# Kernel tuning notes

Hardware: AMD Instinct MI355X
Metric: run time of the kernel (lower is better)

The kernel has to match this reference:

```python
import math
import jax, jax.numpy as jnp
from jax import lax
import numpy as np

D_MODEL = 1024
BATCH = 4
SEQ = 4096
DEPTH = 2

GRID_W = 64
CTX_LEN = 256
N_MOD = 9
D_FF = 2816
EPS = 1e-6
ROPE_BASE = 10000.0
RET_WIDTH = D_MODEL // 2
RET_HEADS = 4
RET_HEAD_DIM = RET_WIDTH // RET_HEADS
RET_CHUNK = 128
S5_WIDTH = D_MODEL - RET_WIDTH
S5_GROUP = 16
S5_GROUPS = S5_WIDTH // S5_GROUP
S5_STATE = 64
S5_DT_MIN = 0.001
S5_DT_MAX = 0.1
AB_IN_WIDTH = 4 * RET_WIDTH + S5_WIDTH
NA_HEADS = 16
NA_HEAD_DIM = D_MODEL // NA_HEADS
NA_KH_MAX = 8
NA_KW = 16
NA_QBLOCK_W = 16
NA_KSPAN_W = 2 * NA_KW
NEG_INF = -1e30


def rms_norm(x, g):
    xf = x.astype(jnp.float32)
    y = xf * lax.rsqrt(jnp.mean(xf * xf, axis=-1, keepdims=True) + EPS)
    return (y * g.astype(jnp.float32)).astype(x.dtype)


def modulate(x, g, shift, scale):
    return rms_norm(x, g) * (1 + scale) + shift


def swiglu(h, w1, w2):
    a, b = jnp.split(h @ w1, 2, axis=-1)
    return (jax.nn.silu(a) * b) @ w2


def axial_rope(x, row, col):
    dh = x.shape[-1]
    half = dh // 2
    quarter = half // 2
    inv = ROPE_BASE ** (-jnp.arange(0, half, 2, dtype=jnp.float32) / half)

    def rot(xp, pos):
        ang = pos.astype(jnp.float32)[:, None] * inv[None, :]
        cos = jnp.cos(ang)[None, :, None, :].astype(x.dtype)
        sin = jnp.sin(ang)[None, :, None, :].astype(x.dtype)
        x1, x2 = xp[..., :quarter], xp[..., quarter:]
        return jnp.concatenate([x1 * cos - x2 * sin, x2 * cos + x1 * sin], axis=-1)

    return jnp.concatenate([rot(x[..., :half], row), rot(x[..., half:], col)], axis=-1)


def retention_scan(q, k, v, log_gamma, s0):
    B, H, L, dk = q.shape
    dv = v.shape[-1]
    C = RET_CHUNK
    N = L // C
    qc = q.reshape(B, H, N, C, dk)
    kc = k.reshape(B, H, N, C, dk)
    vc = v.reshape(B, H, N, C, dv)
    pos = jnp.arange(C, dtype=jnp.float32)
    lg = log_gamma[:, None]
    diff = pos[:, None] - pos[None, :]
    dmask = jnp.where(diff >= 0, jnp.exp(lg[:, :, None] * jnp.maximum(diff, 0.0)), 0.0)
    inner = jnp.einsum('bhnid,bhnjd->bhnij', qc, kc) * dmask[None, :, None]
    o_inner = jnp.einsum('bhnij,bhnje->bhnie', inner, vc)
    k_w = jnp.exp(lg * (C - 1 - pos))
    kv = jnp.einsum('bhnjd,bhnje->nbhde', kc * k_w[None, :, None, :, None], vc)
    chunk_decay = jnp.exp(log_gamma * C)[None, :, None, None]

    def step(s, kv_n):
        return chunk_decay * s + kv_n, s

    s_final, s_prev = lax.scan(step, s0, kv)
    q_w = jnp.exp(lg * (pos + 1.0))
    o_cross = jnp.einsum('bhnid,nbhde->bhnie', qc * q_w[None, :, None, :, None], s_prev)
    return (o_inner + o_cross).reshape(B, H, L, dv), s_final


def retention_mixer(q_l, k_l, v_l, g_l, q_c, k_c, v_c, g_c, decay_logit, row, col, need_ctx):
    def heads(t):
        return t.reshape(t.shape[0], t.shape[1], RET_HEADS, RET_HEAD_DIM)

    def tr(t):
        return jnp.swapaxes(t, 1, 2).astype(jnp.float32)

    kscale = RET_HEAD_DIM ** -0.5
    ql = tr(axial_rope(heads(q_l), row, col))
    kl = tr(axial_rope(heads(k_l), row, col) * kscale)
    vl = tr(heads(v_l))
    qc = tr(heads(q_c))
    kc = tr(heads(k_c) * kscale)
    vc = tr(heads(v_c))
    log_gamma = jax.nn.log_sigmoid(decay_logit.astype(jnp.float32))
    s0 = jnp.zeros((q_l.shape[0], RET_HEADS, RET_HEAD_DIM, RET_HEAD_DIM), jnp.float32)

    def flip(t):
        return jnp.flip(t, axis=2)

    oc_f, sc_f = retention_scan(qc, kc, vc, log_gamma[0], s0)
    oc_b, sc_b = retention_scan(flip(qc), flip(kc), flip(vc), log_gamma[1], s0)
    ol_f, _ = retention_scan(ql, kl, vl, log_gamma[0], sc_f)
    ol_b, _ = retention_scan(flip(ql), flip(kl), flip(vl), log_gamma[1], sc_b)

    def finish(o, g):
        o = o * lax.rsqrt(jnp.mean(o * o, axis=-1, keepdims=True) + EPS)
        Bo, Ho, Lo, do = o.shape
        o = jnp.swapaxes(o, 1, 2).reshape(Bo, Lo, Ho * do)
        return (o * jax.nn.silu(g.astype(jnp.float32))).astype(g.dtype)

    y_l = finish(ol_f + flip(ol_b), g_l)
    y_c = finish(oc_f + flip(oc_b), g_c) if need_ctx else None
    return y_l, y_c


def _ssm_combine(e1, e2):
    a1, b1 = e1
    a2, b2 = e2
    return a1 * a2, a2 * b1 + b2


def ssm_scan(lam_bar, bu):
    a = jnp.broadcast_to(lam_bar, bu.shape)
    _, xs = lax.associative_scan(_ssm_combine, (a, bu), axis=1)
    return xs


def s5_mixer(u_lat, u_ctx, lam_re, lam_im, log_dt, b_re, b_im, c_re, c_im, d_skip, glu_w, glu_b, need_ctx):
    B, L, _ = u_lat.shape
    Lc = u_ctx.shape[1]
    ul = u_lat.astype(jnp.float32).reshape(B, L, S5_GROUPS, S5_GROUP)
    uc = u_ctx.astype(jnp.float32).reshape(B, Lc, S5_GROUPS, S5_GROUP)
    dsk = d_skip.astype(jnp.float32).reshape(S5_GROUPS, S5_GROUP)
    ys_l = dsk * ul
    ys_c = dsk * uc
    for direction in range(2):
        lam = lax.complex(jnp.minimum(lam_re[direction].astype(jnp.float32), -1e-4),
                          lam_im[direction].astype(jnp.float32))
        dt = jnp.exp(log_dt[direction].astype(jnp.float32))[:, None]
        lam_bar = jnp.exp(lam * dt)
        b_bar = ((lam_bar - 1.0) / lam)[..., None] * lax.complex(
            b_re[direction].astype(jnp.float32), b_im[direction].astype(jnp.float32))
        c_mat = lax.complex(c_re[direction].astype(jnp.float32), c_im[direction].astype(jnp.float32))
        if direction == 0:
            order = lambda t: t
        else:
            order = lambda t: jnp.flip(t, axis=1)
        bu_c = jnp.einsum('gpk,blgk->blgp', b_bar, order(uc).astype(jnp.complex64))
        x_c = ssm_scan(lam_bar, bu_c)
        bu_l = jnp.einsum('gpk,blgk->blgp', b_bar, order(ul).astype(jnp.complex64))
        bu_l = bu_l.at[:, 0].add(lam_bar * x_c[:, -1])
        x_l = ssm_scan(lam_bar, bu_l)
        ys_l = ys_l + order(jnp.einsum('gkp,blgp->blgk', c_mat, x_l).real)
        if need_ctx:
            ys_c = ys_c + order(jnp.einsum('gkp,blgp->blgk', c_mat, x_c).real)

    def glu(y, Ly):
        y = jax.nn.gelu(y.reshape(B, Ly, S5_WIDTH))
        y = y * jax.nn.sigmoid(y @ glu_w.astype(jnp.float32) + glu_b.astype(jnp.float32))
        return y.astype(u_lat.dtype)

    y_l = glu(ys_l, L)
    y_c = glu(ys_c, Lc) if need_ctx else None
    return y_l, y_c


def ab_mixer(h_lat, h_ctx, w_in, w_out, decay_logit, lam_re, lam_im, log_dt, b_re, b_im,
             c_re, c_im, d_skip, glu_w, glu_b, row, col, need_ctx):
    cuts = [RET_WIDTH, 2 * RET_WIDTH, 3 * RET_WIDTH, 4 * RET_WIDTH]
    ql, kl, vl, gl, ul = jnp.split(h_lat @ w_in, cuts, axis=-1)
    qc, kc, vc, gc, uc = jnp.split(h_ctx @ w_in, cuts, axis=-1)
    r_l, r_c = retention_mixer(ql, kl, vl, gl, qc, kc, vc, gc, decay_logit, row, col, need_ctx)
    s_l, s_c = s5_mixer(ul, uc, lam_re, lam_im, log_dt, b_re, b_im, c_re, c_im, d_skip, glu_w, glu_b, need_ctx)
    y_l = jnp.concatenate([r_l, s_l], axis=-1) @ w_out
    y_c = (jnp.concatenate([r_c, s_c], axis=-1) @ w_out) if need_ctx else None
    return y_l, y_c


def na_mixer(h_lat, h_ctx, w_qkv, w_o, rpb, need_ctx):
    B, S, _ = h_lat.shape
    rows = S // GRID_W
    kh = min(NA_KH_MAX, rows)
    H, dh = NA_HEADS, NA_HEAD_DIM
    scale = dh ** -0.5
    q, k, v = jnp.split(h_lat @ w_qkv, 3, axis=-1)
    qc, kc, vc = jnp.split(h_ctx @ w_qkv, 3, axis=-1)
    q_g = q.reshape(B, rows, GRID_W, H, dh) * scale
    k_g = k.reshape(B, rows, GRID_W, H, dh)
    v_g = v.reshape(B, rows, GRID_W, H, dh)
    k_c = kc.reshape(B, -1, H, dh)
    v_c = vc.reshape(B, -1, H, dh)
    n_cb = GRID_W // NA_QBLOCK_W
    row_start = jnp.clip(jnp.arange(rows) - kh // 2, 0, rows - kh)
    qcol = np.arange(GRID_W).reshape(n_cb, NA_QBLOCK_W)
    kcol0 = np.clip(np.arange(n_cb) * NA_QBLOCK_W - NA_KW // 2, 0, GRID_W - NA_KSPAN_W)
    kcol = kcol0[:, None] + np.arange(NA_KSPAN_W)
    wstart = np.clip(qcol - NA_KW // 2, 0, GRID_W - NA_KW)
    kc3 = kcol[:, None, :]
    col_valid = jnp.asarray((kc3 >= wstart[..., None]) & (kc3 < wstart[..., None] + NA_KW))
    col_rel = np.clip(kc3 - qcol[..., None], -(NA_KW - 1), NA_KW - 1) + NA_KW - 1
    bias_cols = rpb.astype(jnp.float32)[:, :, col_rel]
    n_loc = kh * NA_KSPAN_W

    def row_block(args):
        r, r0, q_r = args
        k_rows = lax.dynamic_slice_in_dim(k_g, r0, kh, axis=1)
        v_rows = lax.dynamic_slice_in_dim(v_g, r0, kh, axis=1)
        k_blk = k_rows[:, :, kcol]
        v_blk = v_rows[:, :, kcol]
        qb = q_r.reshape(B, n_cb, NA_QBLOCK_W, H, dh)
        s_loc = jnp.einsum('bjqhd,bijlhd->bhjqil', qb, k_blk).astype(jnp.float32)
        rel_r = r0 + jnp.arange(kh) - r + NA_KH_MAX - 1
        bias = jnp.moveaxis(bias_cols[:, rel_r], 1, 3)
        s_loc = jnp.where(col_valid[:, :, None, :], s_loc + bias, NEG_INF)
        s_ctx = jnp.einsum('bjqhd,bkhd->bhjqk', qb, k_c).astype(jnp.float32)
        s = jnp.concatenate([s_loc.reshape(B, H, n_cb, NA_QBLOCK_W, n_loc), s_ctx], axis=-1)
        p = jax.nn.softmax(s, axis=-1).astype(v_g.dtype)
        p_loc = p[..., :n_loc].reshape(B, H, n_cb, NA_QBLOCK_W, kh, NA_KSPAN_W)
        p_ctx = p[..., n_loc:]
        o = (jnp.einsum('bhjqil,bijlhd->bjqhd', p_loc, v_blk)
             + jnp.einsum('bhjqk,bkhd->bjqhd', p_ctx, v_c))
        return o.reshape(B, GRID_W, H * dh)

    o = lax.map(row_block, (jnp.arange(rows), row_start, jnp.moveaxis(q_g, 1, 0)))
    y_l = jnp.moveaxis(o, 0, 1).reshape(B, S, H * dh) @ w_o
    y_c = None
    if need_ctx:
        q_cc = qc.reshape(B, -1, H, dh) * scale
        s = jnp.einsum('bqhd,bkhd->bhqk', q_cc, k_c).astype(jnp.float32)
# ... rest of the reference not shown
```

## Files before the change

kernel.hip:

```cpp
#include <hip/hip_runtime.h>
#include <hip/hip_cooperative_groups.h>
#include <cstdio>
#include <cstdint>
namespace cg = cooperative_groups;

constexpr int DM = 1024, NB = 4, SEQ = 4096, CTXL = 256, FF = 2816, NMOD = 9;
constexpr int ML = NB * SEQ, MC = NB * CTXL, MT = ML + MC;
constexpr int MODW = NMOD * DM;
constexpr float EPS = 1e-6f;

namespace pg8 {
#define PG8_LAS __attribute__((address_space(3)))
typedef unsigned short bf16_t;
typedef short bf16x8 __attribute__((ext_vector_type(8)));
typedef float f32x4 __attribute__((ext_vector_type(4)));
typedef unsigned u32x4 __attribute__((ext_vector_type(4)));
constexpr int BM = 256, BK = 64, HALF = 128, HTB = HALF * BK * 2  , STAGE_BYTES = 8 * HTB, NXCD = 8, WGM = 8;

__host__ __device__ __forceinline__ int lds_byte(int r, int c) { const int st = (r >> 4) * 2 + (c >> 5), rr = r & 15, cc = c & 31, ob = rr * 64 + cc * 2; return st * 1024 + (ob ^ (((ob >> 9) & 1) << 5)); }
__host__ __device__ __forceinline__ void stage_rc(int b, int& R, int& C) { const int st = b / 1024, sb = b % 1024, swz = sb ^ (((sb >> 9) & 1) << 5); R = (st >> 1) * 16 + swz / 64; C = (st & 1) * 32 + (swz % 64) / 2; }
__host__ __device__ __forceinline__ int perm32(int rho) { const int n = rho >> 4, i = rho & 15; return 8 * (i >> 2) + 4 * n + (i & 3); }

struct Unit { int pm, pn, k0, nt, split; };
struct Gemm { const bf16_t* A; const bf16_t* Bt; int M, N, K; };
// ... 256 lines not shown
            PG8_WAIT_V(6); PG8_BAR; PG8_MMA(1, 1, At, B1); PG8_BAR;
            PG8_LDB(B0, 1, 0); PG8_SCHED; PG8_LDA(At, 1, 0); PG8_STAGE(PG8_SA(0, 1), a2 + hstep, voffA);
            PG8_WAIT_L(8); PG8_BAR; PG8_WAIT_L(0); PG8_MMA(0, 0, At, B0); PG8_BAR; PG8_SCHED;
            PG8_LDB(B1, 1, 1); PG8_STAGE(PG8_SB(1, 0), b3, voffB);
            PG8_BAR; PG8_WAIT_L(0); PG8_MMA(0, 1, At, B1); PG8_BAR;
            PG8_LDA(At, 1, 1); PG8_STAGE(PG8_SA(1, 0), a3, voffA);
            PG8_BAR; PG8_WAIT_L(0); PG8_MMA(1, 0, At, B0); PG8_BAR; PG8_SCHED;
            PG8_STAGE(PG8_SB(1, 1), b3 + hstep, voffB);
            PG8_WAIT_V(6); PG8_BAR; PG8_MMA(1, 1, At, B1); PG8_BAR;
            }
        }
        if constexpr (ALIGN_EPI) { if (wr == 0) PG8_BAR; }
        if constexpr (!Epi::AFTER_DRAIN) { E(acc, cur, wr, wc, fr, fq); S.done(cur); }
        if (!has_next) break;
#pragma unroll
        for (int a = 0; a < 2; ++a)
#pragma unroll
            for (int b = 0; b < 2; ++b)
#pragma unroll
                for (int m = 0; m < 4; ++m)
#pragma unroll
                    for (int n = 0; n < 2; ++n) acc[a][b][m][n] = (f32x4){0.f, 0.f, 0.f, 0.f};
        cur = nxt; cA = nA; cB = nB; ++ui;
        if constexpr (ALIGN_EPI) { if (wr == 1) PG8_BAR; }
    }
    PG8_WAIT_V(0);
    if constexpr (!ALIGN_EPI) { if (wr == 0) PG8_BAR; }
    PG8_BAR;
    if constexpr (Epi::AFTER_DRAIN) { E.fused(acc, cur, wr, wc, fr, fq, lds, wid, lane); S.done(cur); }
#undef PG8_SA
#undef PG8_SB
#undef PG8_STAGE
#undef PG8_LDA
#undef PG8_LDB
#undef PG8_MMA
#undef PG8_WAIT_V
#undef PG8_WAIT_L
#undef PG8_BAR
#undef PG8_SCHED
}
}

#define LAS __attribute__((address_space(3)))
typedef unsigned short bf16;
typedef unsigned v4u __attribute__((ext_vector_type(4)));
typedef unsigned v2u __attribute__((ext_vector_type(2)));
typedef float f32x4 __attribute__((ext_vector_type(4)));
typedef float f32x2 __attribute__((ext_vector_type(2)));
typedef short bf16x8 __attribute__((ext_vector_type(8)));
typedef short s16x4 __attribute__((ext_vector_type(4)));

constexpr size_t MiB = 1u << 20;
constexpr size_t WS_MOD   = 1 * MiB;
constexpr size_t WS_ROPE  = WS_MOD + 512 * 1024;
constexpr size_t WS_LB    = WS_ROPE + 64 * 1024;
constexpr size_t WS_LBT   = WS_LB + 64 * 1024;
constexpr size_t WS_BBR   = WS_LBT + 64 * 1024;
constexpr size_t WS_BBI   = WS_BBR + 256 * 1024;
constexpr size_t WS_CM    = WS_BBI + 256 * 1024;
static_assert(WS_CM + 256 * 1024 <= 4 * MiB, "param block");
constexpr size_t WS_W1    = 4 * MiB;
constexpr size_t WS_W2    = 48 * MiB;
constexpr size_t WS_WIN   = 70 * MiB;
constexpr size_t WS_WOUT  = 75 * MiB;
constexpr size_t WS_GLU   = 77 * MiB;
constexpr size_t WS_WQKV  = 78 * MiB;
constexpr size_t WS_WO    = 84 * MiB;
constexpr size_t WS_HCTX  = 86 * MiB;
constexpr size_t WS_XN    = 90 * MiB;
constexpr size_t WS_R     = 124 * MiB;
constexpr size_t WS_HID   = WS_R;
constexpr size_t WS_QKVG  = WS_R;
constexpr size_t WS_U     = WS_R + 68 * MiB;
constexpr size_t WS_KVS   = WS_R + 85 * MiB;
constexpr size_t WS_SF    = WS_R + 119 * MiB;
constexpr size_t WS_YS    = WS_R + 128 * MiB;
constexpr size_t WS_QK    = WS_R;
constexpr size_t WS_VT    = WS_R + 68 * MiB;
constexpr size_t WS_PARTF = WS_R + 96 * MiB;
constexpr size_t WS_PARTM = WS_R;
constexpr size_t WS_END   = WS_R + 145 * MiB;

constexpr size_t WS_BAR = 0;
constexpr int BARLDS_OFF = 131072 + 320;
constexpr int NWAVES = 8, NTHREADS = 512;
constexpr int LDS_BYTES = 147456;

struct Args {
    const float* in[26]; float* out; unsigned char* ws; int probe; int pad;
};
typedef const __attribute__((address_space(4))) Args* KArgs;
__device__ __forceinline__ KArgs kargs() { KArgs p = (KArgs)__builtin_amdgcn_kernarg_segment_ptr(); asm volatile("" : "+s"(p)); return p; }
enum { I_X = 0, I_C, I_CTX, I_CCTX, I_WMOD, I_BMOD, I_NORMG, I_W1, I_W2, I_WIN, I_WOUT, I_DECAY, I_LAMRE, I_LAMIM, I_LOGDT, I_BRE, I_BIM, I_CRE, I_CIM,
       I_S5D, I_GLUW, I_GLUB, I_WQKV, I_WO, I_RPB, I_FINALG };

__device__ __forceinline__ unsigned f2bf(float f) { unsigned u = __builtin_bit_cast(unsigned, f); return (u + 0x7fffu + ((u >> 16) & 1u)) >> 16; }
__device__ __forceinline__ unsigned pk2(float lo, float hi) { return f2bf(lo) | (f2bf(hi) << 16); }
__device__ __forceinline__ float bf2f(unsigned short h) { return __uint_as_float((unsigned)h << 16); }
__device__ __forceinline__ float blo(unsigned w) { return __uint_as_float(w << 16); }
__device__ __forceinline__ float bhi(unsigned w) { return __uint_as_float(w & 0xffff0000u); }
__device__ __forceinline__ int opaque_tid() { int t = threadIdx.x; asm volatile("" : "+v"(t)); return t; }
__device__ __forceinline__ float wave_sum(float v) {
#pragma unroll
    for (int o = 1; o < 64; o <<= 1) v += __shfl_xor(v, o);
    return v;
}
__device__ __forceinline__ void sincos_acc(float x, float& s, float& c) {
    const float k = rintf(x * 0.6366197723675814f);
    float r = fmaf(k, -1.5703125f, x); r = fmaf(k, -4.837512969970703125e-4f, r); r = fmaf(k, -7.54978995489188216e-8f, r);
    const float r2 = r * r;
    float sp = 2.7557319e-6f; sp = fmaf(sp, r2, -1.9841270e-4f); sp = fmaf(sp, r2, 8.3333333e-3f); sp = fmaf(sp, r2, -1.6666667e-1f); sp = fmaf(sp * r2, r, r);
    float cp = -2.7557319e-7f; cp = fmaf(cp, r2, 2.4801587e-5f); cp = fmaf(cp, r2, -1.3888889e-3f); cp = fmaf(cp, r2, 4.1666667e-2f); cp = fmaf(cp, r2, -0.5f); cp = fmaf(cp, r2, 1.0f);
    const int q = ((int)k) & 3;
    s = (q == 0) ? sp : (q == 1) ? cp : (q == 2) ? -sp : -cp;
    c = (q == 0) ? cp : (q == 1) ? -sp : (q == 2) ? -cp : sp;
}
__device__ __forceinline__ float gelu_tanh(float v) {
    const float t = 0.7978845608028654f * (v + 0.044715f * v * v * v);
    const float e = __expf(2.0f * t);
    const float th = 1.0f - 2.0f * __builtin_amdgcn_rcpf(e + 1.0f);
    return 0.5f * v * (1.0f + th);
}

__device__ __forceinline__ int map_row(int kind, int n) {
    if (kind == 1) { const int j = n < FF ? n : n - FF; return 256 * (j >> 7) + (n < FF ? 0 : 128) + (j & 127); }
    if (kind == 2 && n < 1024) { const int tile = n >> 8, hh = (n >> 7) & 1, d = n & 127; return 256 * tile + 128 * ((d >> 5) & 1) + 64 * hh + 32 * (d >> 6) + (d & 31); }
    return n;
}
__device__ __forceinline__ void p0_transpose_item(const float* W, int K, int N, int kind, bf16* WT, LAS float* scr, int item, int lane) {
    const int nblk = N / 32, kb = item / nblk, nb = item % nblk, k0 = 64 * kb, n0 = 32 * nb;
    const int drow = map_row(kind, n0);
#pragma unroll 8
    for (int i = 0; i < 32; ++i) { const int kk = 2 * i + (lane >> 5); scr[kk * 33 + (lane & 31)] = W[(size_t)(k0 + kk) * N + n0 + (lane & 31)]; }
    asm volatile("s_waitcnt lgkmcnt(0)" ::: "memory");
    const int c = lane & 7;
#pragma unroll
    for (int j = 0; j < 4; ++j) { const int n = (lane >> 3) + 8 * j; const LAS float* s = scr + (8 * c) * 33 + n;
        v4u o; o.x = pk2(s[0 * 33], s[1 * 33]); o.y = pk2(s[2 * 33], s[3 * 33]); o.z = pk2(s[4 * 33], s[5 * 33]); o.w = pk2(s[6 * 33], s[7 * 33]);
        *(v4u*)(WT + (size_t)(drow + n) * K + k0 + 8 * c) = o; }
    asm volatile("s_waitcnt lgkmcnt(0)" ::: "memory");
}

struct WDesc { const float* W; bf16* dst; int K, N, kind, items; };
__device__ __forceinline__ WDesc wdesc(KArgs a, int mi) {
    WDesc d;
    if (mi < 4)       { d.W = a->in[I_W1] + (size_t)mi * DM * 2 * FF; d.dst = (bf16*)(a->ws + WS_W1) + (size_t)mi * 2 * FF * DM; d.K = DM; d.N = 2 * FF; d.kind = 1; }
    else if (mi < 8)  { d.W = a->in[I_W2] + (size_t)(mi - 4) * FF * DM; d.dst = (bf16*)(a->ws + WS_W2) + (size_t)(mi - 4) * DM * FF; d.K = FF; d.N = DM; d.kind = 0; }
    else if (mi == 8) { d.W = a->in[I_WIN]; d.dst = (bf16*)(a->ws + WS_WIN); d.K = DM; d.N = 2560; d.kind = 2; }
    else if (mi == 9) { d.W = a->in[I_WOUT]; d.dst = (bf16*)(a->ws + WS_WOUT); d.K = DM; d.N = DM; d.kind = 0; }
    else if (mi == 10){ d.W = a->in[I_GLUW]; d.dst = (bf16*)(a->ws + WS_GLU); d.K = 512; d.N = 512; d.kind = 0; }
    else if (mi == 11){ d.W = a->in[I_WQKV]; d.dst = (bf16*)(a->ws + WS_WQKV); d.K = DM; d.N = 3072; d.kind = 0; }
    else              { d.W = a->in[I_WO]; d.dst = (bf16*)(a->ws + WS_WO); d.K = DM; d.N = DM; d.kind = 0; }
    d.items = (d.K / 64) * (d.N / 32);
    return d;
}
constexpr int NWMAT = 13;

__device__ __forceinline__ void p0_prologue(KArgs a, LAS unsigned char* lds, int G) {
    const int tid = opaque_tid(), lane = tid & 63, wave = __builtin_amdgcn_readfirstlane(tid >> 6);
    {
        LAS float* sv = (LAS float*)lds;
        LAS float* red = (LAS float*)(lds + 32768);
        bool have = false;
        for (int it = blockIdx.x; it < 2 * (MODW / 64); it += G) {
            if (!have) {
                for (int i = tid; i < 5 * DM; i += NTHREADS) { const int b = i >> 10, k = i & 1023; const float v = b < 4 ? a->in[I_C][b * DM + k] : a->in[I_CCTX][k]; sv[k * 8 + b] = v / (1.0f + expf(-v)); }
                __syncthreads(); have = true;
// ... 340 lines not shown
    s5_stage_u(a, us, s5_row0(b, c), g, lane);
    const f32x2 lb = ((const f32x2*)(a->ws + WS_LB))[dg * 64 + p]; const float lr = lb.x, li = lb.y;
    float bbr[16], bbi[16];
#pragma unroll
    for (int k = 0; k < 16; ++k) { bbr[k] = ((const float*)(a->ws + WS_BBR))[(dg * 16 + k) * 64 + p]; bbi[k] = ((const float*)(a->ws + WS_BBI))[(dg * 16 + k) * 64 + p]; }
    float xr = 0.f, xi = 0.f;
    if (dir == 0) { for (int t = 0; t < 64; ++t) S5_STEP(t) }
    else { for (int t = 63; t >= 0; --t) S5_STEP(t) }
    ((f32x2*)(a->ws + WS_SF))[(size_t)wu * 64 + p] = (f32x2){xr, xi};
    asm volatile("s_waitcnt lgkmcnt(0)" ::: "memory");
}
__device__ __forceinline__ void s2_items(KArgs a, int G) {
    const int gtid = blockIdx.x * NTHREADS + opaque_tid(), GT = G * NTHREADS;
    for (int idx = gtid; idx < 4 * 32 * 2 * 64; idx += GT) {
        const int p = idx & 63, bgd = idx >> 6, dir = bgd & 1, g = (bgd >> 1) & 31, dg = dir * 32 + g;
        const f32x2 lt = ((const f32x2*)(a->ws + WS_LBT))[dg * 64 + p];
        f32x2* base = (f32x2*)(a->ws + WS_SF) + (size_t)bgd * 68 * 64 + p;
        const long step = dir == 0 ? 64 : -64;
        f32x2* q0 = base + (dir == 0 ? 0 : 3 * 64); f32x2* q4 = base + (dir == 0 ? 4 * 64 : 67 * 64);
        float cr = 0.f, ci = 0.f;
        f32x2* pl = q0; f32x2* ps = q0;
#pragma unroll
        for (int hb = 0; hb < 2; ++hb) {
            f32x2 v[34];
#pragma unroll
            for (int j = 0; j < 34; ++j) { if (34 * hb + j == 4) pl = q4; v[j] = *pl; pl += step; asm volatile("" : "+v"(pl)); }
#pragma unroll
            for (int j = 0; j < 34; ++j) { if (34 * hb + j == 4) ps = q4; *ps = (f32x2){cr, ci}; ps += step; asm volatile("" : "+v"(ps));
                const float nr = fmaf(lt.x, cr, fmaf(-lt.y, ci, v[j].x)), ni = fmaf(lt.x, ci, fmaf(lt.y, cr, v[j].y)); cr = nr; ci = ni; }
        }
    }
}
__device__ __forceinline__ void s3_unit(KArgs a, LAS unsigned char* wl, int wu, int lane) {
    const int c = wu % 68, bg = wu / 68, g = bg & 31, b = bg >> 5, p = lane, fr = lane & 15, gq = lane >> 4;
    LAS float* us = (LAS float*)wl; LAS unsigned char* xs = wl + 4096;
    const int rowbase = s5_row0(b, c);
    s5_stage_u(a, us, rowbase, g, lane);
    f32x4 acc[4];
#pragma unroll
    for (int i = 0; i < 4; ++i) acc[i] = (f32x4){0.f, 0.f, 0.f, 0.f};
#pragma unroll
    for (int dir = 0; dir < 2; ++dir) {
        const int dg = dir * 32 + g;
        const f32x2 lb = ((const f32x2*)(a->ws + WS_LB))[dg * 64 + p]; const float lr = lb.x, li = lb.y;
        float bbr[16], bbi[16];
#pragma unroll
        for (int k = 0; k < 16; ++k) { bbr[k] = ((const float*)(a->ws + WS_BBR))[(dg * 16 + k) * 64 + p]; bbi[k] = ((const float*)(a->ws + WS_BBI))[(dg * 16 + k) * 64 + p]; }
        bf16x8 cm[4];
#pragma unroll
        for (int ks = 0; ks < 4; ++ks) cm[ks] = *(const bf16x8*)((const bf16*)(a->ws + WS_CM) + (size_t)(dg * 16 + fr) * 128 + 32 * ks + 8 * gq);
        const f32x2 x0 = ((const f32x2*)(a->ws + WS_SF))[((size_t)((b * 32 + g) * 2 + dir) * 68 + c) * 64 + p];
        float xr = x0.x, xi = x0.y;
#pragma unroll
        for (int half = 0; half < 2; ++half) {
            const int hs = dir ? 1 - half : half;
            for (int tt = 0; tt < 32; ++tt) {
                const int tl = dir ? 31 - tt : tt, t = 32 * hs + tl;
                S5_STEP(t)
                *(LAS unsigned*)(xs + tl * 256 + (((p >> 2) ^ (tl & 15)) * 16) + (p & 3) * 4) = pk2(xr, xi);
            }
            asm volatile("s_waitcnt lgkmcnt(0)" ::: "memory");
#pragma unroll
            for (int th = 0; th < 2; ++th) {
                const int row = 16 * th + fr;
                f32x4 d = acc[2 * hs + th];
#pragma unroll
                for (int ks = 0; ks < 4; ++ks) { const bf16x8 xf = *(const LAS bf16x8*)(xs + row * 256 + (((4 * ks + gq) ^ (row & 15)) * 16)); d = MFMA16(cm[ks], xf, d); }
                acc[2 * hs + th] = d;
            }
            asm volatile("s_waitcnt lgkmcnt(0)" ::: "memory");
        }
    }
    const f32x4 dsk = *(const f32x4*)(a->in[I_S5D] + 16 * g + 4 * gq);
    bf16* YS = (bf16*)(a->ws + WS_YS);
#pragma unroll
    for (int T4 = 0; T4 < 4; ++T4) {
        const int t = 16 * T4 + fr; const f32x4 u4 = *(const LAS f32x4*)(us + t * 16 + 4 * gq);
        const f32x4 y = acc[T4] + dsk * u4;
        *(v2u*)(YS + (size_t)(rowbase + t) * 512 + 16 * g + 4 * gq) = (v2u){pk2(gelu_tanh(y[0]), gelu_tanh(y[1])), pk2(gelu_tanh(y[2]), gelu_tanh(y[3]))};
    }
    asm volatile("s_waitcnt lgkmcnt(0)" ::: "memory");
}

__device__ __forceinline__ void na_unit(KArgs a, int wu, int lane) {
    const int r = wu & 63, cb = (wu >> 6) & 3, h = (wu >> 8) & 15, b = wu >> 12, fr = lane & 15, g = lane >> 4;
    const bf16* QK = (const bf16*)(a->ws + WS_QK); const bf16* VT = (const bf16*)(a->ws + WS_VT); bf16* AO = (bf16*)(a->ws + WS_XN);
    const int r0 = min(max(r - 4, 0), 56), kcol0 = min(max(16 * cb - 8, 0), 32);
    const int tq0 = b * SEQ + r * 64 + 16 * cb;
    const unsigned qoff = (unsigned)(fr * 2048 + 8 * g);
    const bf16* qb = QK + (size_t)tq0 * 2048 + 64 * h;
    bf16x8 qf[2]; qf[0] = *(const bf16x8*)(qb + qoff); qf[1] = *(const bf16x8*)(qb + qoff + 32);
    const unsigned koffl = (unsigned)((8 * (fr >> 2) + (fr & 3)) * 2048 + 8 * g);
    const unsigned voffl = (unsigned)(fr * MT + 8 * g);
    const int cq = 16 * cb + fr, ws = min(max(cq - 8, 0), 48);
    int bidx[8]; bool bval[8];
#pragma unroll
    for (int j = 0; j < 8; ++j) { const int kc = kcol0 + 8 * g + (j & 3) + 4 * (j >> 2); bval[j] = kc >= ws && kc < ws + 16; bidx[j] = min(max(kc - cq + 15, 0), 30); }
    const float* rpb = a->in[I_RPB] + (size_t)h * 15 * 31;
    f32x4 o[4];
#pragma unroll
    for (int dt = 0; dt < 4; ++dt) o[dt] = (f32x4){0.f, 0.f, 0.f, 0.f};
    float mrun = -1e30f, lsum = 0.f;
#pragma unroll
    for (int half = 0; half < 2; ++half) {
        f32x4 sc[8][2];
#pragma unroll
        for (int i = 0; i < 8; ++i) {
            const int tok0 = half == 0 ? b * SEQ + (r0 + i) * 64 + kcol0 : ML + b * CTXL + 32 * i;
            const bf16* kb = QK + (size_t)tok0 * 2048 + 1024 + 64 * h;
            f32x4 sa = (f32x4){0.f, 0.f, 0.f, 0.f}, sb = sa;
            sa = MFMA16(*(const bf16x8*)(kb + koffl), qf[0], sa); sa = MFMA16(*(const bf16x8*)(kb + koffl + 32), qf[1], sa);
            sb = MFMA16(*(const bf16x8*)(kb + koffl + 4 * 2048), qf[0], sb); sb = MFMA16(*(const bf16x8*)(kb + koffl + 4 * 2048 + 32), qf[1], sb);
            if (half == 0) {
                const float* bp = rpb + (r0 + i - r + 7) * 31;
#pragma unroll
                for (int rr = 0; rr < 4; ++rr) { sa[rr] = bval[rr] ? sa[rr] + bp[bidx[rr]] : -1e30f; sb[rr] = bval[4 + rr] ? sb[rr] + bp[bidx[4 + rr]] : -1e30f; }
            }
            sc[i][0] = sa; sc[i][1] = sb;
        }
        float mx = -1e30f;
#pragma unroll
        for (int i = 0; i < 8; ++i)
#pragma unroll
            for (int t = 0; t < 2; ++t) mx = fmaxf(mx, fmaxf(fmaxf(sc[i][t][0], sc[i][t][1]), fmaxf(sc[i][t][2], sc[i][t][3])));
        mx = fmaxf(mx, __shfl_xor(mx, 16)); mx = fmaxf(mx, __shfl_xor(mx, 32));
        const float mnew = fmaxf(mrun, mx);
        const float resc = __builtin_amdgcn_exp2f((mrun - mnew) * 1.4426950408889634f);
        mrun = mnew; lsum *= resc;
#pragma unroll
        for (int dt = 0; dt < 4; ++dt) o[dt] = o[dt] * resc;
        const float mneg = -mnew * 1.4426950408889634f;
        float ls = 0.f;
#pragma unroll
        for (int i = 0; i < 8; ++i)
#pragma unroll
            for (int t = 0; t < 2; ++t)
#pragma unroll
                for (int rr = 0; rr < 4; ++rr) { const float pv = __builtin_amdgcn_exp2f(fmaf(sc[i][t][rr], 1.4426950408889634f, mneg)); sc[i][t][rr] = pv; ls += pv; }
        lsum += ls;
#pragma unroll
        for (int i = 0; i < 8; ++i) {
            const bf16x8 pf = pack8(sc[i][0], sc[i][1]);
            const int tok0 = half == 0 ? b * SEQ + (r0 + i) * 64 + kcol0 : ML + b * CTXL + 32 * i;
            const bf16* vb = VT + (size_t)(64 * h) * MT + tok0;
#pragma unroll
            for (int dt = 0; dt < 4; ++dt) o[dt] = MFMA16(*(const bf16x8*)(vb + voffl + (unsigned)(16 * dt * MT)), pf, o[dt]);
        }
    }
    lsum += __shfl_xor(lsum, 16); lsum += __shfl_xor(lsum, 32);
    const float rl = 1.0f / lsum;
    bf16* ob = AO + (size_t)tq0 * DM + 64 * h;
#pragma unroll
    for (int dt = 0; dt < 4; ++dt)
        *(v2u*)(ob + (unsigned)(fr * DM + 16 * dt + 4 * g)) = (v2u){pk2(o[dt][0] * rl, o[dt][1] * rl), pk2(o[dt][2] * rl, o[dt][3] * rl)};
}

#ifndef STAGE
#define STAGE 6
#endif
#define GSYNC() xcd_barrier(bar)
#ifndef REP_A
#define REP_A 1
#endif
#ifndef REP_B
#define REP_B 1
#endif
#ifndef REP_MODE
#define REP_MODE 0
#endif
#ifndef REP_G1
#define REP_G1 1
#endif
#ifndef REP_G2
#define REP_G2 1
#endif
#ifndef REP_NORM
#define REP_NORM 1
#endif
#ifndef REP_N
#define REP_N 1
#endif

template <class Epi>
__device__ __forceinline__ void run_gemm(LAS unsigned char* lds, const bf16* A, const bf16* Bt, int M, int N, int K, int G, const Epi& E) {
    pg8::Gemm g{A, Bt, M, N, K}; pg8::StaticOrder S; S.init(M, N, G, (int)blockIdx.x, K);
    pg8::gemm_phase<Epi, pg8::StaticOrder, true, true>(lds, g, S, E);
}
template <class Epi>
__device__ __forceinline__ void run_gemm_splitctx(LAS unsigned char* lds, const bf16* A, const bf16* Bt, int N, int K, int nsplit, int G, const Epi& E) {
    pg8::Gemm g{A, Bt, MT, N, K}; pg8::SplitCtxOrder S; S.init(ML, MC, N, K, G, (int)blockIdx.x, nsplit);
    pg8::gemm_phase<Epi, pg8::SplitCtxOrder, true, true>(lds, g, S, E);
}

__device__ __forceinline__ void ffn_block(KArgs a, LAS unsigned char* lds, const XcdBarrier& bar, int G, int layer, int f, const float* rin_lat, const float* rin_ctx, int nrows, const float* part_in, int npart_in) {
    const float* MODL = (const float*)(a->ws + WS_MOD) + (size_t)layer * 5 * MODW;
    float* hl = a->out; float* hc = (float*)(a->ws + WS_HCTX);
    bf16* XN = (bf16*)(a->ws + WS_XN); bf16* HID = (bf16*)(a->ws + WS_HID);
    const bf16* W1b = (const bf16*)(a->ws + WS_W1) + (size_t)(layer * 2 + f) * 2 * FF * DM;
    const bf16* W2b = (const bf16*)(a->ws + WS_W2) + (size_t)(layer * 2 + f) * DM * FF;
    for (int rep = 1; rep < REP_NORM; ++rep) { norm_phase(rin_lat, rin_ctx, XN, a->in[I_NORMG] + (size_t)(layer * 3 + (f ? 2 : 0)) * DM, MODL, f ? 6 : 0, nrows, G, nullptr, 0, hc); GSYNC(); }
    norm_phase(rin_lat, rin_ctx, XN, a->in[I_NORMG] + (size_t)(layer * 3 + (f ? 2 : 0)) * DM, MODL, f ? 6 : 0, nrows, G, part_in, npart_in, hc);
    GSYNC();
    for (int rep = 0; rep < REP_G1; ++rep) {
    { pg8::EpiSwiglu E{HID, FF}; run_gemm(lds, XN, W1b, nrows, 2 * FF, DM, G, E); }
    GSYNC(); }
    for (int rep = 0; rep < REP_G2; ++rep) {
    { pg8::EpiResid E{rin_lat, rin_ctx, hl, hc, MODL + (f ? 8 : 2) * DM, (float*)(a->ws + WS_PARTF), rep == REP_G2 - 1 ? 0.5f : 0.0f};
      if (nrows == MT) run_gemm_splitctx(lds, HID, W2b, DM, FF, 11, G, E); else run_gemm(lds, HID, W2b, nrows, DM, FF, G, E); }
    GSYNC(); }
}

__global__ void __launch_bounds__(NTHREADS, 2) fwd_megakernel(Args a_unused) {
#define a kargs()
    extern __shared__ __attribute__((aligned(16))) unsigned char lds_raw[];
    LAS unsigned char* lds = (LAS unsigned char*)lds_raw;
    cg::grid_group grid = cg::this_grid();
    const int G = gridDim.x;
#define LANEWAVE() const int tid = opaque_tid(), lane = tid & 63, wave = __builtin_amdgcn_readfirstlane(tid >> 6)
#define hl (a->out)
#define hc ((float*)(a->ws + WS_HCTX))
#define XN ((bf16*)(a->ws + WS_XN))
#define MOD0 ((const float*)(a->ws + WS_MOD))
#define MOD1 (MOD0 + 5 * MODW)

    if (threadIdx.x < 8) ((LAS unsigned*)(lds + BARLDS_OFF))[threadIdx.x] = 0u;
    __syncthreads();
    const XcdBarrier bar = xcd_barrier_post((unsigned*)(a->ws + WS_BAR), (volatile LAS unsigned*)(lds + BARLDS_OFF));

    p0_prologue(a, lds, G);
    grid.sync();
    xcd_barrier_census(bar);

    if (STAGE == 0) {
        const int gtid = blockIdx.x * NTHREADS + opaque_tid(), GT = G * NTHREADS;
        for (int i = gtid; i < ML * DM / 4; i += GT) ((f32x4*)hl)[i] = ((const f32x4*)a->in[I_X])[i];
        GSYNC();
    }
    if (STAGE >= 1) ffn_block(a, lds, bar, G, 0, 0, a->in[I_X], hc, MT, nullptr, 0);
    if (STAGE >= 2) {
        norm_phase(hl, hc, XN, a->in[I_NORMG] + 1 * DM, MOD0, 3, MT, G, (const float*)(a->ws + WS_PARTF), 11, hc);
        GSYNC();
        { pg8::EpiWin E{(bf16*)(a->ws + WS_QKVG), (bf16*)(a->ws + WS_U), (const float*)(a->ws + WS_ROPE)}; run_gemm(lds, XN, (const bf16*)(a->ws + WS_WIN), MT, 2560, DM, G, E); }
        GSYNC();
        for (int rep = 0; rep < REP_A; ++rep) {
        { LANEWAVE(); for (int u = blockIdx.x; u < 544 + 2176; u += G) { if (rep > 0 && ((REP_MODE == 1 && u >= 544) || (REP_MODE == 2 && u < 544))) continue; if (u < 544) r1_unit(a, lds, u); else s1_unit(a, lds + wave * S5_WLDS, (u - 544) * 8 + wave, lane); } }
        GSYNC(); }
        r2_items(a, G); s2_items(a, G);
        GSYNC();
        for (int rep = 0; rep < REP_B; ++rep) {
        { LANEWAVE(); for (int u = blockIdx.x; u < 544 + 1088; u += G) { if (rep > 0 && ((REP_MODE == 1 && u >= 544) || (REP_MODE == 2 && u < 544))) continue; if (u < 544) r3_unit(a, lds, u); else s3_unit(a, lds + wave * S5_WLDS, (u - 544) * 8 + wave, lane); } }
        GSYNC(); }
        { pg8::EpiGlu E{(const bf16*)(a->ws + WS_YS), XN, a->in[I_GLUB]}; run_gemm(lds, (const bf16*)(a->ws + WS_YS), (const bf16*)(a->ws + WS_GLU), MT, 512, 512, G, E); }
        GSYNC();
        { pg8::EpiResid E{hl, hc, hl, hc, MOD0 + 5 * DM, (float*)(a->ws + WS_PARTM), 1.0f}; run_gemm_splitctx(lds, XN, (const bf16*)(a->ws + WS_WOUT), DM, DM, 8, G, E); }
        GSYNC();
    }
    if (STAGE >= 3) ffn_block(a, lds, bar, G, 0, 1, hl, hc, MT, (const float*)(a->ws + WS_PARTM), 8);
    if (STAGE >= 4) ffn_block(a, lds, bar, G, 1, 0, hl, hc, MT, (const float*)(a->ws + WS_PARTF), 11);
    if (STAGE >= 5) {
        norm_phase(hl, hc, XN, a->in[I_NORMG] + 4 * DM, MOD1, 3, MT, G, (const float*)(a->ws + WS_PARTF), 11, hc);
        GSYNC();
        { pg8::EpiBf16S E{(bf16*)(a->ws + WS_QK), 2048, 4, 0.125f}; run_gemm(lds, XN, (const bf16*)(a->ws + WS_WQKV), MT, 2048, DM, G, E); }
        { pg8::EpiBf16S E{(bf16*)(a->ws + WS_VT), MT, 0, 1.0f}; run_gemm(lds, (const bf16*)(a->ws + WS_WQKV) + (size_t)2048 * DM, XN, DM, MT, DM, G, E); }
        GSYNC();
        for (int rep = 0; rep < REP_N; ++rep) {
        { LANEWAVE(); for (int u = blockIdx.x; u < 2048; u += G) na_unit(a, u * 8 + wave, lane); }
        GSYNC(); }
        { pg8::EpiResid E{hl, hc, hl, hc, MOD1 + 5 * DM, nullptr, 1.0f}; run_gemm(lds, XN, (const bf16*)(a->ws + WS_WO), ML, DM, DM, G, E); }
        GSYNC();
    }
    if (STAGE >= 6) ffn_block(a, lds, bar, G, 1, 1, hl, hc, ML, nullptr, 0);
    final_norm_phase(a->out, a->in[I_FINALG], G);
#undef a
#undef hl
#undef hc
#undef XN
#undef MOD0
#undef MOD1
}

extern "C" void kernel_launch(void* const* d_in, const int* in_sizes, int n_in, void* d_out, int out_size, void* d_ws, size_t ws_size, hipStream_t stream) {
    static int grid = 0;
    if (grid == 0) {
        if (n_in != 26 || out_size != ML * DM || ws_size < WS_END) { fprintf(stderr, "kernel_launch: unexpected problem (n_in %d, out %d, ws %zu)\n", n_in, out_size, ws_size); grid = -1; return; }
        int dev = 0, cus = 0, per_cu = 0;
        if (hipGetDevice(&dev) != hipSuccess || hipDeviceGetAttribute(&cus, hipDeviceAttributeMultiprocessorCount, dev) != hipSuccess) { grid = -1; return; }
        if (hipFuncSetAttribute((const void*)fwd_megakernel, hipFuncAttributeMaxDynamicSharedMemorySize, LDS_BYTES) != hipSuccess) { fprintf(stderr, "kernel_launch: hipFuncSetAttribute failed\n"); grid = -1; return; }
        if (hipOccupancyMaxActiveBlocksPerMultiprocessor(&per_cu, (const void*)fwd_megakernel, NTHREADS, LDS_BYTES) != hipSuccess || per_cu < 1) { fprintf(stderr, "kernel_launch: occupancy query failed (%d)\n", per_cu); (void)hipGetLastError(); grid = -1; return; }
        grid = cus * per_cu;
    }
    if (grid < 0) return;
    if (hipMemsetAsync((char*)d_ws + WS_BAR, 0, 16384, stream) != hipSuccess) { fprintf(stderr, "kernel_launch: memset failed\n"); return; }
    Args a{};
    for (int i = 0; i < 26; ++i) a.in[i] = (const float*)d_in[i];
    a.out = (float*)d_out; a.ws = (unsigned char*)d_ws; a.probe = 0; a.pad = 0;
    void* args[] = {&a};
    hipError_t e = hipLaunchCooperativeKernel((const void*)fwd_megakernel, dim3(grid), dim3(NTHREADS), args, LDS_BYTES, stream);
    if (e != hipSuccess) fprintf(stderr, "kernel_launch: cooperative launch failed: %s (grid %d)\n", hipGetErrorString(e), grid);
}
```

Baseline: 2.421 ms.

## Stage neighbourhood-attention K/V tiles in LDS shared across eight query rows

```diff
diff --git a/kernel.hip b/kernel.hip
--- a/kernel.hip
+++ b/kernel.hip
@@ -362,7 +362,7 @@
 constexpr size_t WS_END   = WS_R + 145 * MiB;
 
 constexpr size_t WS_BAR = 0;
-constexpr int BARLDS_OFF = 131072 + 320;
+constexpr int BARLDS_OFF = 147456 - 64;
 constexpr int NWAVES = 8, NTHREADS = 512;
 constexpr int LDS_BYTES = 147456;
 
@@ -869,69 +869,108 @@
     asm volatile("s_waitcnt lgkmcnt(0)" ::: "memory");
 }
 
-__device__ __forceinline__ void na_unit(KArgs a, int wu, int lane) {
-    const int r = wu & 63, cb = (wu >> 6) & 3, h = (wu >> 8) & 15, b = wu >> 12, fr = lane & 15, g = lane >> 4;
+constexpr int NA_KSTR = 144, NA_VSTR = 976, NA_VCSTR = 528;
+constexpr int NA_VOFF = 480 * NA_KSTR;
+constexpr int NA_VCOFF = 256 * NA_KSTR;
+__device__ __forceinline__ void na_unit(KArgs a, LAS unsigned char* lds, int unit) {
+    const int tid = opaque_tid(), lane = tid & 63, wave = __builtin_amdgcn_readfirstlane(tid >> 6);
+    const int rb = unit & 7, cb = (unit >> 3) & 3, h = (unit >> 5) & 15, b = unit >> 9, fr = lane & 15, g = lane >> 4;
     const bf16* QK = (const bf16*)(a->ws + WS_QK); const bf16* VT = (const bf16*)(a->ws + WS_VT); bf16* AO = (bf16*)(a->ws + WS_XN);
-    const int r0 = min(max(r - 4, 0), 56), kcol0 = min(max(16 * cb - 8, 0), 32);
+    const int kcol0 = min(max(16 * cb - 8, 0), 32);
+    const int Rlo = min(max(8 * rb - 4, 0), 56), nrows = min(max(8 * rb + 3, 0), 56) + 8 - Rlo;
+    const int r = 8 * rb + wave, r0 = min(max(r - 4, 0), 56);
+    {
+        const bf16* kg = QK + (size_t)(b * SEQ + Rlo * 64 + kcol0) * 2048 + 1024 + 64 * h;
+        { v4u t[8]; const int lim = nrows * 256;
+#pragma unroll
+          for (int it = 0; it < 8; ++it) { const int n = tid + NTHREADS * it, key = n >> 3, ch = n & 7, kr = key >> 5, co = key & 31; if (n < lim) t[it] = *(const v4u*)(kg + (size_t)(kr * 64 + co) * 2048 + 8 * ch); }
+#pragma unroll
+          for (int it = 0; it < 8; ++it) { const int n = tid + NTHREADS * it, key = n >> 3, ch = n & 7; if (n < lim) *(LAS v4u*)(lds + key * NA_KSTR + ch * 16) = t[it]; } }
+        const bf16* vg = VT + (size_t)(64 * h) * MT + b * SEQ + Rlo * 64 + kcol0;
+        { v4u t[8];
+#pragma unroll
+          for (int it = 0; it < 8; ++it) { const int n = tid + NTHREADS * it, d = n / 60, rem = n - d * 60, kr = rem >> 2, c4 = rem & 3; if (n < 64 * 60 && kr < nrows) t[it] = *(const v4u*)(vg + (size_t)d * MT + kr * 64 + 8 * c4); }
+#pragma unroll
+          for (int it = 0; it < 8; ++it) { const int n = tid + NTHREADS * it, d = n / 60, rem = n - d * 60, kr = rem >> 2, c4 = rem & 3; if (n < 64 * 60 && kr < nrows) *(LAS v4u*)(lds + NA_VOFF + d * NA_VSTR + (kr * 32 + 8 * c4) * 2) = t[it]; } }
+    }
     const int tq0 = b * SEQ + r * 64 + 16 * cb;
+    const bf16* qb = QK + (size_t)tq0 * 2048 + 64 * h;
     const unsigned qoff = (unsigned)(fr * 2048 + 8 * g);
-    const bf16* qb = QK + (size_t)tq0 * 2048 + 64 * h;
     bf16x8 qf[2]; qf[0] = *(const bf16x8*)(qb + qoff); qf[1] = *(const bf16x8*)(qb + qoff + 32);
-    const unsigned koffl = (unsigned)((8 * (fr >> 2) + (fr & 3)) * 2048 + 8 * g);
-    const unsigned voffl = (unsigned)(fr * MT + 8 * g);
+    const int koffl = (8 * (fr >> 2) + (fr & 3)) * NA_KSTR + 16 * g;
     const int cq = 16 * cb + fr, ws = min(max(cq - 8, 0), 48);
-    int bidx[8]; bool bval[8];
-#pragma unroll
-    for (int j = 0; j < 8; ++j) { const int kc = kcol0 + 8 * g + (j & 3) + 4 * (j >> 2); bval[j] = kc >= ws && kc < ws + 16; bidx[j] = min(max(kc - cq + 15, 0), 30); }
+    const int vbase = kcol0 + 8 * g - ws, ibase = kcol0 + 8 * g - cq + 15;
     const float* rpb = a->in[I_RPB] + (size_t)h * 15 * 31;
     f32x4 o[4];
 #pragma unroll
     for (int dt = 0; dt < 4; ++dt) o[dt] = (f32x4){0.f, 0.f, 0.f, 0.f};
     float mrun = -1e30f, lsum = 0.f;
+    __syncthreads();
 #pragma unroll
     for (int half = 0; half < 2; ++half) {
-        f32x4 sc[8][2];
-#pragma unroll
-        for (int i = 0; i < 8; ++i) {
-            const int tok0 = half == 0 ? b * SEQ + (r0 + i) * 64 + kcol0 : ML + b * CTXL + 32 * i;
-            const bf16* kb = QK + (size_t)tok0 * 2048 + 1024 + 64 * h;
-            f32x4 sa = (f32x4){0.f, 0.f, 0.f, 0.f}, sb = sa;
-            sa = MFMA16(*(const bf16x8*)(kb + koffl), qf[0], sa); sa = MFMA16(*(const bf16x8*)(kb + koffl + 32), qf[1], sa);
-            sb = MFMA16(*(const bf16x8*)(kb + koffl + 4 * 2048), qf[0], sb); sb = MFMA16(*(const bf16x8*)(kb + koffl + 4 * 2048 + 32), qf[1], sb);
-            if (half == 0) {
-                const float* bp = rpb + (r0 + i - r + 7) * 31;
-#pragma unroll
-                for (int rr = 0; rr < 4; ++rr) { sa[rr] = bval[rr] ? sa[rr] + bp[bidx[rr]] : -1e30f; sb[rr] = bval[4 + rr] ? sb[rr] + bp[bidx[4 + rr]] : -1e30f; }
+        if (half == 1) {
+            __syncthreads();
+            const bf16* kg = QK + (size_t)(ML + b * CTXL) * 2048 + 1024 + 64 * h;
+            v4u t[8];
+#pragma unroll
+            for (int it = 0; it < 4; ++it) { const int n = tid + NTHREADS * it, key = n >> 3, ch = n & 7; t[it] = *(const v4u*)(kg + (size_t)key * 2048 + 8 * ch); }
+            const bf16* vg = VT + (size_t)(64 * h) * MT + ML + b * CTXL;
+#pragma unroll
+            for (int it = 0; it < 4; ++it) { const int n = tid + NTHREADS * it, d = n >> 5, c = n & 31; t[4 + it] = *(const v4u*)(vg + (size_t)d * MT + 8 * c); }
+#pragma unroll
+            for (int it = 0; it < 4; ++it) { const int n = tid + NTHREADS * it, key = n >> 3, ch = n & 7; *(LAS v4u*)(lds + key * NA_KSTR + ch * 16) = t[it]; }
+#pragma unroll
+            for (int it = 0; it < 4; ++it) { const int n = tid + NTHREADS * it, d = n >> 5, c = n & 31; *(LAS v4u*)(lds + NA_VCOFF + d * NA_VCSTR + c * 16) = t[4 + it]; }
+            __syncthreads();
+        }
+        const int kbase = half == 0 ? (r0 - Rlo) * 32 : 0;
+        const LAS unsigned char* kl = lds + kbase * NA_KSTR + koffl;
+        const LAS unsigned char* vl = half == 0 ? lds + NA_VOFF + fr * NA_VSTR + (kbase + 8 * g) * 2 : lds + NA_VCOFF + fr * NA_VCSTR + (8 * g) * 2;
+        const int vstr16 = 16 * (half == 0 ? NA_VSTR : NA_VCSTR);
+#pragma unroll
+        for (int qt = 0; qt < 2; ++qt) {
+            f32x4 sc[4][2];
+#pragma unroll
+            for (int ii = 0; ii < 4; ++ii) {
+                const int i = 4 * qt + ii;
+                const LAS unsigned char* kp = kl + i * 32 * NA_KSTR;
+                f32x4 sa = (f32x4){0.f, 0.f, 0.f, 0.f}, sb = sa;
+                sa = MFMA16(*(const LAS bf16x8*)kp, qf[0], sa); sa = MFMA16(*(const LAS bf16x8*)(kp + 64), qf[1], sa);
+                sb = MFMA16(*(const LAS bf16x8*)(kp + 4 * NA_KSTR), qf[0], sb); sb = MFMA16(*(const LAS bf16x8*)(kp + 4 * NA_KSTR + 64), qf[1], sb);
+                if (half == 0) {
+                    const float* bp = rpb + (r0 + i - r + 7) * 31;
+#pragma unroll
+                    for (int rr = 0; rr < 4; ++rr) { const float b0 = bp[min(max(ibase + rr, 0), 30)], b1 = bp[min(max(ibase + 4 + rr, 0), 30)];
+                        sa[rr] = (unsigned)(vbase + rr) < 16u ? sa[rr] + b0 : -1e30f; sb[rr] = (unsigned)(vbase + 4 + rr) < 16u ? sb[rr] + b1 : -1e30f; }
+                }
+                sc[ii][0] = sa; sc[ii][1] = sb;
             }
-            sc[i][0] = sa; sc[i][1] = sb;
-        }
-        float mx = -1e30f;
-#pragma unroll
-        for (int i = 0; i < 8; ++i)
-#pragma unroll
-            for (int t = 0; t < 2; ++t) mx = fmaxf(mx, fmaxf(fmaxf(sc[i][t][0], sc[i][t][1]), fmaxf(sc[i][t][2], sc[i][t][3])));
-        mx = fmaxf(mx, __shfl_xor(mx, 16)); mx = fmaxf(mx, __shfl_xor(mx, 32));
-        const float mnew = fmaxf(mrun, mx);
-        const float resc = __builtin_amdgcn_exp2f((mrun - mnew) * 1.4426950408889634f);
-        mrun = mnew; lsum *= resc;
-#pragma unroll
-        for (int dt = 0; dt < 4; ++dt) o[dt] = o[dt] * resc;
-        const float mneg = -mnew * 1.4426950408889634f;
-        float ls = 0.f;
-#pragma unroll
-        for (int i = 0; i < 8; ++i)
-#pragma unroll
-            for (int t = 0; t < 2; ++t)
-#pragma unroll
-                for (int rr = 0; rr < 4; ++rr) { const float pv = __builtin_amdgcn_exp2f(fmaf(sc[i][t][rr], 1.4426950408889634f, mneg)); sc[i][t][rr] = pv; ls += pv; }
-        lsum += ls;
-#pragma unroll
-        for (int i = 0; i < 8; ++i) {
-            const bf16x8 pf = pack8(sc[i][0], sc[i][1]);
-            const int tok0 = half == 0 ? b * SEQ + (r0 + i) * 64 + kcol0 : ML + b * CTXL + 32 * i;
-            const bf16* vb = VT + (size_t)(64 * h) * MT + tok0;
-#pragma unroll
-            for (int dt = 0; dt < 4; ++dt) o[dt] = MFMA16(*(const bf16x8*)(vb + voffl + (unsigned)(16 * dt * MT)), pf, o[dt]);
+            float mx = -1e30f;
+#pragma unroll
+            for (int ii = 0; ii < 4; ++ii)
+#pragma unroll
+                for (int t = 0; t < 2; ++t) mx = fmaxf(mx, fmaxf(fmaxf(sc[ii][t][0], sc[ii][t][1]), fmaxf(sc[ii][t][2], sc[ii][t][3])));
+            mx = fmaxf(mx, __shfl_xor(mx, 16)); mx = fmaxf(mx, __shfl_xor(mx, 32));
+            const float mnew = fmaxf(mrun, mx);
+            const float resc = __builtin_amdgcn_exp2f((mrun - mnew) * 1.4426950408889634f);
+            mrun = mnew; lsum *= resc;
+#pragma unroll
+            for (int dt = 0; dt < 4; ++dt) o[dt] = o[dt] * resc;
+            const float mneg = -mnew * 1.4426950408889634f;
+            float ls = 0.f;
+#pragma unroll
+            for (int ii = 0; ii < 4; ++ii)
+#pragma unroll
+                for (int t = 0; t < 2; ++t)
+#pragma unroll
+                    for (int rr = 0; rr < 4; ++rr) { const float pv = __builtin_amdgcn_exp2f(fmaf(sc[ii][t][rr], 1.4426950408889634f, mneg)); sc[ii][t][rr] = pv; ls += pv; }
+            lsum += ls;
+#pragma unroll
+            for (int ii = 0; ii < 4; ++ii) {
+                const bf16x8 pf = pack8(sc[ii][0], sc[ii][1]);
+#pragma unroll
+                for (int dt = 0; dt < 4; ++dt) o[dt] = MFMA16(*(const LAS bf16x8*)(vl + dt * vstr16 + (4 * qt + ii) * 64), pf, o[dt]);
+            }
         }
     }
     lsum += __shfl_xor(lsum, 16); lsum += __shfl_xor(lsum, 32);
@@ -940,6 +979,7 @@
 #pragma unroll
     for (int dt = 0; dt < 4; ++dt)
         *(v2u*)(ob + (unsigned)(fr * DM + 16 * dt + 4 * g)) = (v2u){pk2(o[dt][0] * rl, o[dt][1] * rl), pk2(o[dt][2] * rl, o[dt][3] * rl)};
+    __syncthreads();
 }
 
 #ifndef STAGE
@@ -1051,7 +1091,7 @@
         { pg8::EpiBf16S E{(bf16*)(a->ws + WS_VT), MT, 0, 1.0f}; run_gemm(lds, (const bf16*)(a->ws + WS_WQKV) + (size_t)2048 * DM, XN, DM, MT, DM, G, E); }
         GSYNC();
         for (int rep = 0; rep < REP_N; ++rep) {
-        { LANEWAVE(); for (int u = blockIdx.x; u < 2048; u += G) na_unit(a, u * 8 + wave, lane); }
+        for (int u = blockIdx.x; u < 2048; u += G) na_unit(a, lds, u);
         GSYNC(); }
         { pg8::EpiResid E{hl, hc, hl, hc, MOD1 + 5 * DM, nullptr, 1.0f}; run_gemm(lds, XN, (const bf16*)(a->ws + WS_WO), ML, DM, DM, G, E); }
         GSYNC();
```

Result: faster. 2.227 ms (-8.0%).
